# Performance work log

Hardware: AMD Instinct MI355X
Metric: run time of the kernel (lower is better)

Reference implementation:

```python
import math
import jax, jax.numpy as jnp
from jax import lax
import numpy as np

D_MODEL = 2048
BATCH = 2
SEQ = 4096
DEPTH = 1

GRID_W = 64
CTX_LEN = 256
N_ADA = 9
D_FF = 5632
SSM_WIDTH = 1024
SSM_GROUP = 16
SSM_GROUPS = SSM_WIDTH // SSM_GROUP
SSM_STATE = 64
RET_HEADS = 8
RET_DK = 128
RET_DV = 256
RET_QK_WIDTH = RET_HEADS * RET_DK
RET_V_WIDTH = RET_HEADS * RET_DV
RET_CHUNK = 128
ROPE_BASE = 10000.0
NORM_EPS = 1e-6
MIX_SPLITS = (SSM_WIDTH, RET_QK_WIDTH, RET_QK_WIDTH, RET_V_WIDTH, RET_V_WIDTH, D_MODEL, D_MODEL)
MIX_IN_WIDTH = sum(MIX_SPLITS)


def rmsnorm(h, g):
    hf = h.astype(jnp.float32)
    hf = hf * lax.rsqrt(jnp.mean(hf * hf, axis=-1, keepdims=True) + NORM_EPS)
    return (hf * g.astype(jnp.float32)).astype(h.dtype)


def head_rmsnorm(o):
    of = o.astype(jnp.float32)
    return of * lax.rsqrt(jnp.mean(of * of, axis=-1, keepdims=True) + NORM_EPS)


def ada_pre(h, ada, i, g):
    return rmsnorm(h, g) * (1.0 + ada[:, :, 3 * i + 1]) + ada[:, :, 3 * i]


def ada_post(h, out, ada, i, g, res_w):
    return (h + res_w * ada[:, :, 3 * i + 2] * rmsnorm(out, g)).astype(h.dtype)


def swiglu(h, w_in, w_out):
    gt, up = jnp.split(h @ w_in, 2, axis=-1)
    return (jax.nn.silu(gt) * up) @ w_out


def _flip(t, axis, rev):
    return jnp.flip(t, axis=axis) if rev else t


def rope_1d(t, pos):
    half = t.shape[-1] // 2
    inv = ROPE_BASE ** (-jnp.arange(half, dtype=jnp.float32) / half)
    ang = pos.astype(jnp.float32)[:, None] * inv
    cos = jnp.cos(ang).astype(t.dtype)
    sin = jnp.sin(ang).astype(t.dtype)
    t1, t2 = t[..., :half], t[..., half:]
    return jnp.concatenate([t1 * cos - t2 * sin, t1 * sin + t2 * cos], axis=-1)


def rope_2d(t, row, col):
    half = t.shape[-1] // 2
    return jnp.concatenate([rope_1d(t[..., :half], row), rope_1d(t[..., half:], col)], axis=-1)


def split_heads(t, dh):
    b, l, _ = t.shape
    return t.reshape(b, l, -1, dh).transpose(0, 2, 1, 3)


def merge_heads(o):
    b, h, l, dh = o.shape
    return o.transpose(0, 2, 1, 3).reshape(b, l, h * dh)


def complex_affine_combine(e1, e2):
    a1r, a1i, b1r, b1i = e1
    a2r, a2i, b2r, b2i = e2
    ar = a2r * a1r - a2i * a1i
    ai = a2r * a1i + a2i * a1r
    br = a2r * b1r - a2i * b1i + b2r
    bi = a2r * b1i + a2i * b1r + b2i
    return ar, ai, br, bi


def s5_scan(u, lam_re, lam_im, log_step, b_re, b_im, c_re, c_im, h0_re, h0_im, with_output):
    f32 = jnp.float32
    lam_re, lam_im = lam_re.astype(f32), lam_im.astype(f32)
    b_re, b_im = b_re.astype(f32), b_im.astype(f32)
    step = jnp.exp(log_step.astype(f32))[:, None]
    mag = jnp.exp(lam_re * step)
    a_re, a_im = mag * jnp.cos(lam_im * step), mag * jnp.sin(lam_im * step)
    den = lam_re * lam_re + lam_im * lam_im
    num_re, num_im = a_re - 1.0, a_im
    k_re = (num_re * lam_re + num_im * lam_im) / den
    k_im = (num_im * lam_re - num_re * lam_im) / den
    bb_re = k_re[..., None] * b_re - k_im[..., None] * b_im
    bb_im = k_re[..., None] * b_im + k_im[..., None] * b_re
    x_re = jnp.einsum('blgc,gpc->lbgp', u, bb_re)
    x_im = jnp.einsum('blgc,gpc->lbgp', u, bb_im)
    x_re = x_re.at[0].add(a_re * h0_re - a_im * h0_im)
    x_im = x_im.at[0].add(a_re * h0_im + a_im * h0_re)
    seq_len = u.shape[1]
    ar = jnp.broadcast_to(a_re, (seq_len, 1) + a_re.shape)
    ai = jnp.broadcast_to(a_im, (seq_len, 1) + a_im.shape)
    _, _, h_re, h_im = lax.associative_scan(complex_affine_combine, (ar, ai, x_re, x_im), axis=0)
    final = (h_re[-1], h_im[-1])
    if not with_output:
        return None, final
    y = (jnp.einsum('lbgp,gcp->blgc', h_re, c_re.astype(f32))
         - jnp.einsum('lbgp,gcp->blgc', h_im, c_im.astype(f32)))
    return y, final


def retention_chunked(q, k, v, log_gamma, s0, strict, with_output):
    b, h, seq_len, dk = k.shape
    dv = v.shape[-1]
    n = seq_len // RET_CHUNK
    kc = k.reshape(b, h, n, RET_CHUNK, dk)
    vc = v.reshape(b, h, n, RET_CHUNK, dv)
    pos = jnp.arange(RET_CHUNK, dtype=jnp.float32)
    lg = log_gamma[:, None]
    w_end = jnp.exp(lg * (RET_CHUNK - 1.0 - pos))
    kv = jnp.einsum('bhncd,bhnce->nbhde', kc * w_end[None, :, None, :, None], vc)
    g_chunk = jnp.exp(log_gamma * RET_CHUNK)[None, :, None, None]

    def step(s, inc):
        return g_chunk * s + inc, s

    s_final, s_in = lax.scan(step, s0, kv)
    if not with_output:
        return None, s_final
    qc = q.reshape(b, h, n, RET_CHUNK, dk)
    diff = pos[:, None] - pos[None, :]
    mask = diff > 0 if strict else diff >= 0
    decay = jnp.where(mask, jnp.exp(lg[:, :, None] * jnp.where(mask, diff, 0.0)), 0.0)
    scores = jnp.einsum('bhnid,bhnjd->bhnij', qc, kc) * decay[None, :, None]
    o = jnp.einsum('bhnij,bhnje->bhnie', scores, vc)
    w_in = jnp.exp(lg * (pos + 1.0))
    o = o + jnp.einsum('bhnid,nbhde->bhnie', qc * w_in[None, :, None, :, None], s_in)
    return o.reshape(b, h, seq_len, dv), s_final


def merge_branches(y_ssm, o_ret, g, gs, gr, ssm_glu_w, ret_w_proj, mix_w_out):
    a = jax.nn.gelu(y_ssm)
    ga, gb = jnp.split(a @ ssm_glu_w, 2, axis=-1)
    ssm_branch = ga * jax.nn.sigmoid(gb)
    ret_branch = (jax.nn.silu(g) * o_ret) @ ret_w_proj
    merged = jax.nn.sigmoid(gs) * ssm_branch + jax.nn.sigmoid(gr) * ret_branch
    return merged @ mix_w_out


def token_mixer(u_x, u_c, w_in, lam_re, lam_im, log_step, b_re, b_im, c_re, c_im, d_skip,
                glu_w, decay_logit, ret_w_proj, w_out, with_ctx_out):
    f32 = jnp.float32
    b, seq_len, _ = u_x.shape
    ctx_len = u_c.shape[1]
    dt = u_x.dtype
    rows = seq_len // GRID_W
    row = jnp.repeat(jnp.arange(rows, dtype=jnp.int32), GRID_W)
    col = jnp.tile(jnp.arange(GRID_W, dtype=jnp.int32), rows)
    cuts = [int(v) for v in np.cumsum(MIX_SPLITS)[:-1]]
    s_x, q_x, k_x, v_x, g_x, gs_x, gr_x = jnp.split(u_x @ w_in, cuts, axis=-1)
    s_c, q_c, k_c, v_c, g_c, gs_c, gr_c = jnp.split(u_c @ w_in, cuts, axis=-1)

    us_x = s_x.astype(f32).reshape(b, seq_len, SSM_GROUPS, SSM_GROUP)
    us_c = s_c.astype(f32).reshape(b, ctx_len, SSM_GROUPS, SSM_GROUP)
    dg = d_skip.astype(f32).reshape(SSM_GROUPS, SSM_GROUP)
    y_x = dg * us_x
    y_c = dg * us_c
    h_zero = jnp.zeros((b, SSM_GROUPS, SSM_STATE), f32)
    for d in range(2):
        rev = d == 1
        prm = (lam_re[d], lam_im[d], log_step[d], b_re[d], b_im[d], c_re[d], c_im[d])
        yc_d, (hc_re, hc_im) = s5_scan(_flip(us_c, 1, rev), *prm, h_zero, h_zero, with_ctx_out)
        yx_d, _ = s5_scan(_flip(us_x, 1, rev), *prm, hc_re, hc_im, True)
        y_x = y_x + _flip(yx_d, 1, rev)
        if with_ctx_out:
            y_c = y_c + _flip(yc_d, 1, rev)

    q_scale = RET_DK ** -0.5
    qx = rope_2d(split_heads(q_x, RET_DK), row, col) * q_scale
    kx = rope_2d(split_heads(k_x, RET_DK), row, col)
    vx = split_heads(v_x, RET_DV)
    qc = split_heads(q_c, RET_DK) * q_scale
    kc = split_heads(k_c, RET_DK)
    vc = split_heads(v_c, RET_DV)
    log_gamma = jax.nn.log_sigmoid(decay_logit.astype(f32))
    s_zero = jnp.zeros((b, RET_HEADS, RET_DK, RET_DV), f32)
    ox_dirs = []
    oc_dirs = []
    for d in range(2):
        rev = d == 1
        oc_d, s_ctx = retention_chunked(_flip(qc, 2, rev), _flip(kc, 2, rev), _flip(vc, 2, rev),
                                        log_gamma[d], s_zero, rev, with_ctx_out)
        ox_d, _ = retention_chunked(_flip(qx, 2, rev), _flip(kx, 2, rev), _flip(vx, 2, rev),
                                    log_gamma[d], s_ctx, rev, True)
        ox_dirs.append(_flip(ox_d, 2, rev))
        if with_ctx_out:
            oc_dirs.append(_flip(oc_d, 2, rev))
    o_x = merge_heads(head_rmsnorm(ox_dirs[0] + ox_dirs[1])).astype(dt)

    out_x = merge_branches(y_x.reshape(b, seq_len, SSM_WIDTH).astype(dt), o_x, g_x, gs_x, gr_x,
                           glu_w, ret_w_proj, w_out)
    if not with_ctx_out:
        return out_x, None
    o_c = merge_heads(head_rmsnorm(oc_dirs[0] + oc_dirs[1])).astype(dt)
    out_c = merge_branches(y_c.reshape(b, ctx_len, SSM_WIDTH).astype(dt), o_c, g_c, gs_c, gr_c,
                           glu_w, ret_w_proj, w_out)
    return out_x, out_c


def setup_inputs(seed: int = 0) -> dict:
    key = jax.random.key(seed)
    ks = jax.random.split(key, 24)
    f32 = jnp.float32
    G, P, H = SSM_GROUPS, SSM_STATE, RET_HEADS

    def normal(k, shape, scale):
        return jax.random.normal(k, shape, f32) * scale

    n_idx = jnp.arange(P, dtype=f32)
    heads = jnp.arange(H, dtype=f32)
    decay_base = jnp.log(2.0 ** (5.0 + heads) - 1.0)
    return {
        "x": normal(ks[0], (BATCH, SEQ, D_MODEL), 1.0),
        "c": normal(ks[1], (BATCH, D_MODEL), 1.0),
        "ctx": normal(ks[2], (BATCH, CTX_LEN, D_MODEL), 1.0),
        "c_ctx": normal(ks[3], (D_MODEL,), 1.0),
        "ada_w": normal(ks[4], (DEPTH, D_MODEL, N_ADA * D_MODEL), 0.5 * D_MODEL ** -0.5),
        "ada_b": normal(ks[5], (DEPTH, N_ADA * D_MODEL), 0.02),
        "norm_g": 1.0 + normal(ks[6], (DEPTH, 6, D_MODEL), 0.02),
        "ffn_w_in": normal(ks[7], (DEPTH, 2, D_MODEL, 2 * D_FF), D_MODEL ** -0.5),
        "ffn_w_out": normal(ks[8], (DEPTH, 2, D_FF, D_MODEL), D_FF ** -0.5),
        "mix_w_in": normal(ks[9], (DEPTH, D_MODEL, MIX_IN_WIDTH), D_MODEL ** -0.5),
        "ssm_lam_re": -0.5 + normal(ks[10], (DEPTH, 2, G, P), 0.01),
        "ssm_lam_im": math.pi * n_idx + normal(ks[11], (DEPTH, 2, G, P), 0.01),
        "ssm_log_step": jax.random.uniform(ks[12], (DEPTH, 2, G), f32, math.log(1e-3), math.log(1e-1)),
        "ssm_b_re": normal(ks[13], (DEPTH, 2, G, P, SSM_GROUP), (2 * SSM_GROUP) ** -0.5),
        "ssm_b_im": normal(ks[14], (DEPTH, 2, G, P, SSM_GROUP), (2 * SSM_GROUP) ** -0.5),
        "ssm_c_re": normal(ks[15], (DEPTH, 2, G, SSM_GROUP, P), P ** -0.5),
        "ssm_c_im": normal(ks[16], (DEPTH, 2, G, SSM_GROUP, P), P ** -0.5),
        "ssm_d": normal(ks[17], (DEPTH, SSM_WIDTH), 1.0),
        "ssm_glu_w": normal(ks[18], (DEPTH, SSM_WIDTH, 2 * D_MODEL), SSM_WIDTH ** -0.5),
        "ret_decay_logit": decay_base + normal(ks[19], (DEPTH, 2, H), 0.05),
        "ret_w_proj": normal(ks[20], (DEPTH, RET_V_WIDTH, D_MODEL), RET_V_WIDTH ** -0.5),
        "mix_w_out": normal(ks[21], (DEPTH, D_MODEL, D_MODEL), D_MODEL ** -0.5),
    }


def reference(x, c, ctx, c_ctx, ada_w, ada_b, norm_g, ffn_w_in, ffn_w_out, mix_w_in,
              ssm_lam_re, ssm_lam_im, ssm_log_step, ssm_b_re, ssm_b_im, ssm_c_re, ssm_c_im,
              ssm_d, ssm_glu_w, ret_decay_logit, ret_w_proj, mix_w_out):
# ... rest of the reference not shown
```

## Files before the change

kernel.hip:

```cpp
#include <hip/hip_runtime.h>
#include <cstdio>
#include <cstdint>

#define GAS __attribute__((address_space(1)))
#define LAS __attribute__((address_space(3)))
typedef unsigned short bf16;
typedef unsigned v4u __attribute__((ext_vector_type(4)));
typedef unsigned v2u __attribute__((ext_vector_type(2)));
typedef float f32x4 __attribute__((ext_vector_type(4)));
typedef float f32x2 __attribute__((ext_vector_type(2)));
typedef short bf16x8 __attribute__((ext_vector_type(8)));
typedef short bf16x4 __attribute__((ext_vector_type(4)));

constexpr int D = 2048, NB = 2, SEQ = 4096, MX = NB * SEQ, LC = 256, MC = NB * LC, MT = MX + MC;
constexpr int DFF = 5632, NFF = 2 * DFF, SW = 1024, NMIX = 11264, NH = 8, DK = 128, DV = 256, CH = 128, NCH = SEQ / CH;
constexpr int NADA = 9 * D;
constexpr float EPS = 1e-6f;
constexpr int NWAVES = 8;

constexpr size_t MiB = 1u << 20;
constexpr size_t WS_CTL = 0, CTL_ZERO_BYTES = 1 * MiB;
constexpr size_t WS_W1T = 1 * MiB, WS_W2T = 45 * MiB, WS_WMT = 67 * MiB, WS_WGT = 115 * MiB, WS_WPT = 123 * MiB, WS_WOT = 131 * MiB, WS_W3T = 139 * MiB, WS_W4T = 183 * MiB;
constexpr size_t WS_ABUF = 205 * MiB;
constexpr size_t WS_HBUF = 239 * MiB;
constexpr size_t WS_OBUF = 335 * MiB;
constexpr size_t WS_US = 403 * MiB;
constexpr size_t WS_Q = 420 * MiB, WS_QF = 436 * MiB, WS_QB = 452 * MiB;
constexpr size_t WS_K = 468 * MiB;
constexpr size_t WS_KFT = 484 * MiB, WS_KBT = 500 * MiB, WS_KFTC = 516 * MiB, WS_KBTC = 517 * MiB;
constexpr size_t WS_VT = 518 * MiB, WS_VTC = 550 * MiB;
constexpr size_t WS_YF = 552 * MiB;
constexpr size_t WS_S5WE = WS_YF, WS_S5WY1 = WS_YF + 8 * MiB, WS_S5WY2 = WS_YF + 16 * MiB, WS_S5KT = WS_YF + 24 * MiB, WS_S5BRF = WS_YF + 26 * MiB, WS_S5APOW = WS_YF + 28 * MiB;
constexpr size_t WS_S5E = WS_ABUF, WS_S5ZH = WS_ABUF + 17 * MiB;
constexpr int S5_ROWS = 272;
constexpr size_t WS_AGLU = 584 * MiB;
constexpr size_t WS_TAB = 600 * MiB;
constexpr size_t WS_END = 602 * MiB;
constexpr size_t TAB_ROPE = 0, TAB_LG2 = 16384, TAB_AR = 32768, TAB_AI = 65536, TAB_END = 131072;
constexpr int CW_BAR = 4096;
constexpr size_t CTL_ADA = 65536;

#define RLX_AGENT __ATOMIC_RELAXED, __HIP_MEMORY_SCOPE_AGENT
#define LDS_WAIT() asm volatile("s_waitcnt lgkmcnt(0)" ::: "memory")
#define VM_WAIT() asm volatile("s_waitcnt vmcnt(0)" ::: "memory")

__device__ __forceinline__ unsigned f2bf(float f) { unsigned u = __builtin_bit_cast(unsigned, f); return (u + 0x7fffu + ((u >> 16) & 1u)) >> 16; }
__device__ __forceinline__ unsigned pk2(float lo, float hi) { return f2bf(lo) | (f2bf(hi) << 16); }
__device__ __forceinline__ unsigned cvt_pk_bf16(float lo, float hi) { unsigned r; asm volatile("v_cvt_pk_bf16_f32 %0, %1, %2" : "=v"(r) : "v"(lo), "v"(hi)); return r; }
__device__ __forceinline__ float bflo(unsigned w) { return __builtin_bit_cast(float, w << 16); }
__device__ __forceinline__ float bfhi(unsigned w) { return __builtin_bit_cast(float, w & 0xffff0000u); }
__device__ __forceinline__ float fast_sigmoid(float x) { return __builtin_amdgcn_rcpf(1.0f + __builtin_amdgcn_exp2f(-1.4426950408889634f * x)); }
__device__ __forceinline__ float fast_silu(float x) { return x * fast_sigmoid(x); }
__device__ __forceinline__ float gelu_tanh(float x) { const float u = 0.7978845608028654f * (x + 0.044715f * x * x * x); return x * fast_sigmoid(2.0f * u); }
__device__ __forceinline__ int lane_id() { return (int)__builtin_amdgcn_mbcnt_hi(~0u, __builtin_amdgcn_mbcnt_lo(~0u, 0u)); }
__device__ __forceinline__ float shfl_xor_l(float v, int mask, int lane) { return __builtin_bit_cast(float, __builtin_amdgcn_ds_bpermute((lane ^ mask) << 2, __builtin_bit_cast(int, v))); }
__device__ __forceinline__ float wave_sum(float v, int lane) {
#pragma unroll
    for (int o = 1; o < 64; o <<= 1) v += shfl_xor_l(v, o, lane);
    return v;
}

#define XB_TMO      128
#define XB_XCNT(j)  (256  + 64 * (j))
#define XB_XSUB(j)  (1280 + 64 * (j))
#define XB_XGEN(j)  (2304 + 64 * (j))
#define XB_TOP      3328
#define XB_TOPGEN   3392
#define XCD_BAR_WORDS 3456
#define XB_SPIN_CAP (1u << 18)
__device__ __forceinline__ unsigned xb_ld(unsigned* p)              { return __hip_atomic_load(p, __ATOMIC_RELAXED, __HIP_MEMORY_SCOPE_AGENT); }
__device__ __forceinline__ unsigned xb_add(unsigned* p, unsigned v) { return __hip_atomic_fetch_add(p, v, __ATOMIC_RELAXED, __HIP_MEMORY_SCOPE_AGENT); }
__device__ __forceinline__ unsigned xb_xcc_id() { return (unsigned)__builtin_amdgcn_s_getreg((3 << 11) | 20) & 0xFu; }
#define XB_SPIN(cond, bar) do { unsigned _sp = 0; while (cond) { __builtin_amdgcn_s_sleep(1); \
    if ((++_sp & 255u) == 0u) { if (xb_ld(&(bar)[XB_TMO])) break; if (_sp > XB_SPIN_CAP) { atomicAdd(&(bar)[XB_TMO], 1u); break; } } } } while (0)
struct XcdBarrier { unsigned* bar; unsigned x; volatile LAS unsigned* st; };
__device__ __forceinline__ XcdBarrier xcd_barrier_post(unsigned* bar, volatile LAS unsigned* st) {
    XcdBarrier b; b.bar = bar; b.x = xb_xcc_id(); b.st = st;
    if (threadIdx.x == 0) (void)xb_add(&bar[XB_XCNT(b.x)], 1u);
    return b;
}
__device__ __forceinline__ void xcd_barrier_complete(unsigned* bar, unsigned x, unsigned& nloc, unsigned& nx) {
    const unsigned G = gridDim.x * gridDim.y * gridDim.z;
// ... 417 lines not shown
    LAS unsigned char* lds; volatile LAS unsigned* MISC; unsigned* ctl;
    int wave, vcu, G;
    float* out; unsigned char* ws;
};
typedef const Args __attribute__((address_space(4)))* KArgsPtr;
__device__ __forceinline__ KArgsPtr kargs() { KArgsPtr p = (KArgsPtr)__builtin_amdgcn_kernarg_segment_ptr(); asm volatile("" : "+s"(p)); return p; }
#define FIN(k) ((const float*)kargs()->in[k])

__device__ __forceinline__ int map_pair(int n, int half) { const int h = n < half ? n : n - half, up = n >= half; return 256 * (h >> 7) + 128 * up + (h & 127); }
__device__ __forceinline__ int map_mix(int n) {
    if (n < 1024 || n >= 3072) return n;
    const int base = n & ~127, d = n & 127, p = d >> 6, e = d & 63, s = e >> 5, i = e & 31, t = 32 * p + i;
    return base + 32 * (t >> 4) + 8 * ((t >> 2) & 3) + 4 * s + (t & 3);
}
template <int MAPID>
__device__ __forceinline__ void transpose_item(const float* W, int ldw, int K, int nblk, bf16* WT, int row_off, int half, LAS float* scr, int item, int lane) {
    const int kb = item / nblk, nb = item % nblk, k0 = 64 * kb, n0 = 32 * nb;
    float wv[32];
#pragma unroll
    for (int i = 0; i < 32; ++i) wv[i] = W[(size_t)(k0 + 2 * i + (lane >> 5)) * ldw + n0 + (lane & 31)];
#pragma unroll
    for (int i = 0; i < 32; ++i) scr[(2 * i + (lane >> 5)) * 33 + (lane & 31)] = wv[i];
    LDS_WAIT(); asm volatile("" ::: "memory");
    const int c = lane & 7;
#pragma unroll
    for (int j = 0; j < 4; ++j) { const int n = (lane >> 3) + 8 * j; const LAS float* s = scr + (8 * c) * 33 + n;
        v4u o; o.x = pk2(s[0 * 33], s[1 * 33]); o.y = pk2(s[2 * 33], s[3 * 33]); o.z = pk2(s[4 * 33], s[5 * 33]); o.w = pk2(s[6 * 33], s[7 * 33]);
        const int nn = n0 + n; const int dr = MAPID == 0 ? nn : (MAPID == 1 ? map_pair(nn, half) : map_mix(nn));
        *(v4u*)(WT + (size_t)(row_off + dr) * K + k0 + 8 * c) = o; }
    LDS_WAIT(); asm volatile("" ::: "memory");
}
__device__ __forceinline__ void sincos_d(double x, double& s, double& c) {
    const double TWO_PI = 6.283185307179586476925286766559;
    x -= TWO_PI * __builtin_rint(x / TWO_PI);
    const double h = 0.125 * x, h2 = h * h;
    double sn = h * (1.0 + h2 * (-1.0 / 6 + h2 * (1.0 / 120 + h2 * (-1.0 / 5040 + h2 * (1.0 / 362880 + h2 * (-1.0 / 39916800 + h2 * (1.0 / 6227020800.0)))))));
    double cs = 1.0 + h2 * (-0.5 + h2 * (1.0 / 24 + h2 * (-1.0 / 720 + h2 * (1.0 / 40320 + h2 * (-1.0 / 3628800 + h2 * (1.0 / 479001600.0 + h2 * (-1.0 / 87178291200.0)))))));
#pragma unroll
    for (int k = 0; k < 3; ++k) { const double s2 = 2.0 * sn * cs, c2 = 1.0 - 2.0 * sn * sn; sn = s2; cs = c2; }
    s = sn; c = cs;
}
__device__ __forceinline__ double exp_d(double x) {
    const double y = x * (1.0 / 4096.0);
    double e = 1.0 + y * (1.0 + y * (0.5 + y * (1.0 / 6 + y * (1.0 / 24 + y * (1.0 / 120 + y * (1.0 / 720))))));
#pragma unroll
    for (int k = 0; k < 12; ++k) e = e * e;
    return e;
}
__device__ __forceinline__ double log1p_small_d(double z) {
    const double t = z / (2.0 + z), t2 = t * t;
    return 2.0 * t * (1.0 + t2 * (1.0 / 3 + t2 * (1.0 / 5 + t2 * (1.0 / 7 + t2 * (1.0 / 9 + t2 * (1.0 / 11))))));
}

__device__ __forceinline__ void phase_prologue(Frame& F0, const Args& args, const bool do_ada) {
    Frame& F = F0; int lane_ = lane_id(); asm volatile("" : "+v"(lane_));
    LAS float* scr = (LAS float*)(F.lds + F.wave * 16384);
    const int gw = F.vcu * NWAVES + F.wave, NGW = F.G * NWAVES;
    unsigned char* ws = F.ws;
    {
        const int gt = gw * 64 + lane_, NT = NGW * 64;
        unsigned char* tab = ws + WS_TAB;
        for (int idx = gt; idx < 2048; idx += NT) {
            const int pos = idx >> 5, i = idx & 31;
            const double inv = exp_d(-(double)i * (9.210340371976182736 / 32.0));
            double s, c; sincos_d((double)pos * inv, s, c);
            ((f32x2*)(tab + TAB_ROPE))[idx] = (f32x2){(float)c, (float)s};
        }
        for (int idx = gt; idx < 16; idx += NT) {
            const double x = (double)FIN(19)[idx];
            ((float*)(tab + TAB_LG2))[idx] = (float)(-log1p_small_d(exp_d(-x)) * 1.4426950408889634074);
        }
        for (int idx = gt; idx < 2 * 64 * 64; idx += NT) {
            const int dg = idx >> 6, p = idx & 63;
            const double lr = (double)FIN(10)[idx], li = (double)FIN(11)[idx], step = exp_d((double)FIN(12)[dg]);
            const double mag = exp_d(lr * step); double sn, cs; sincos_d(li * step, sn, cs);
            const double ar = mag * cs, ai = mag * sn, den = lr * lr + li * li, nr = ar - 1.0, ni = ai;
            const double kr = (nr * lr + ni * li) / den, ki = (ni * lr - nr * li) / den;
            ((float*)(tab + TAB_AR))[idx] = (float)ar; ((float*)(tab + TAB_AI))[idx] = (float)ai;
            { f32x2* apw = (f32x2*)(ws + WS_S5APOW) + (size_t)dg * 17 * 64 + p; double pr = 1.0, pi = 0.0;
              for (int k = 0; k < 17; ++k) { apw[k * 64] = (f32x2){(float)pr, (float)pi}; const double t = pr * ar - pi * ai; pi = pr * ai + pi * ar; pr = t; } }
            float* brf = (float*)(ws + WS_S5BRF) + (size_t)idx * 32;
            const float* bre = FIN(13) + (size_t)idx * 16; const float* bim = FIN(14) + (size_t)idx * 16;
            for (int c = 0; c < 16; ++c) { const double br = (double)bre[c], bi = (double)bim[c];
                brf[2 * c] = (float)(kr * br - ki * bi); brf[2 * c + 1] = (float)(kr * bi + ki * br); }
        }
    }
    if (do_ada) {
        float* ADA = (float*)(ws + WS_CTL + CTL_ADA);
        const float* aw = FIN(4);
        for (int it = gw; it < 16 * 72; it += NGW) {
            const int kc = it / 72, cb = it % 72, k0 = kc * 128, col = cb * 256 + 4 * lane_;
            for (int i = lane_; i < 384; i += 64) { const int v = i >> 7, k = i & 127; const float x = v == 0 ? FIN(1)[k0 + k] : (v == 1 ? FIN(1)[D + k0 + k] : FIN(3)[k0 + k]); scr[i] = x / (1.0f + __expf(-x)); }
            LDS_WAIT(); asm volatile("" ::: "memory");
            f32x4 a0 = {0.f, 0.f, 0.f, 0.f}, a1 = a0, a2 = a0;
#pragma unroll 8
            for (int k = 0; k < 128; ++k) { const f32x4 w = *(const f32x4*)(aw + (size_t)(k0 + k) * NADA + col); a0 += w * scr[k]; a1 += w * scr[128 + k]; a2 += w * scr[256 + k]; }
#pragma unroll
            for (int j = 0; j < 4; ++j) { __hip_atomic_fetch_add(ADA + col + j, a0[j], RLX_AGENT); __hip_atomic_fetch_add(ADA + NADA + col + j, a1[j], RLX_AGENT); __hip_atomic_fetch_add(ADA + 2 * NADA + col + j, a2[j], RLX_AGENT); }
            LDS_WAIT(); asm volatile("" ::: "memory");
        }
    }
    {
        constexpr int I1 = (D / 64) * (NFF / 32), I2 = (DFF / 64) * (D / 32), IM = (D / 64) * (NMIX / 32), IK = (D / 64) * (1024 / 32), IG = (SW / 64) * (2 * D / 32), IP = (D / 64) * (D / 32);
        constexpr int NITEMS = 2 * I1 + 2 * I2 + IM + IG + 2 * IP;
        for (int it = gw; it < NITEMS; it += NGW) {
            int r = it;
            if (r < I2) { transpose_item<0>(FIN(8) + (size_t)DFF * D, D, DFF, D / 32, (bf16*)(ws + WS_W4T), 0, 0, scr, r, lane_); continue; } r -= I2;
            if (r < I1) { transpose_item<1>(FIN(7) + (size_t)D * NFF, NFF, D, NFF / 32, (bf16*)(ws + WS_W3T), 0, DFF, scr, r, lane_); continue; } r -= I1;
            if (r < IP) { transpose_item<0>(FIN(21), D, D, D / 32, (bf16*)(ws + WS_WOT), 0, 0, scr, r, lane_); continue; } r -= IP;
            if (r < IP) { transpose_item<0>(FIN(20), D, D, D / 32, (bf16*)(ws + WS_WPT), 0, 0, scr, r, lane_); continue; } r -= IP;
            if (r < IG) { transpose_item<1>(FIN(18), 2 * D, SW, 2 * D / 32, (bf16*)(ws + WS_WGT), 0, D, scr, r, lane_); continue; } r -= IG;
            if (r < IM) { transpose_item<2>(FIN(9), NMIX, D, NMIX / 32, (bf16*)(ws + WS_WMT), 0, 0, scr, r, lane_); continue; } r -= IM;
            if (r < I2) { transpose_item<0>(FIN(8), D, DFF, D / 32, (bf16*)(ws + WS_W2T), 0, 0, scr, r, lane_); continue; } r -= I2;
            transpose_item<1>(FIN(7), NFF, D, NFF / 32, (bf16*)(ws + WS_W1T), 0, DFF, scr, r, lane_);
        }
    }
}

template <int MODE>
__device__ __forceinline__ void phase_rows(Frame& F0, const Args& args) {
    Frame& F = F0; int lane_ = lane_id(); asm volatile("" : "+v"(lane_));
    const int gw = F.vcu * NWAVES + F.wave, NGW = F.G * NWAVES;
    const float* ADA = (const float*)(F.ws + WS_CTL + CTL_ADA);
    const float* adab = FIN(5); const float* ng = FIN(6);
    const bf16* O = (const bf16*)(F.ws + WS_OBUF);
    bf16* A = (bf16*)(F.ws + WS_ABUF);
    const int nrows = (MODE <= 1) ? MT : MX;
    for (int r = gw; r < nrows; r += NGW) {
        const int av = r < MX ? (r >> 12) : 2;
        const float* ada = ADA + (size_t)av * NADA;
        f32x4 h[8];
        const float* hsrc = (MODE <= 1) ? (r < MX ? FIN(0) + (size_t)r * D : FIN(2) + (size_t)(r - MX) * D) : F.out + (size_t)r * D;
#pragma unroll
        for (int j = 0; j < 8; ++j) h[j] = *(const f32x4*)(hsrc + 256 * j + 4 * lane_);
        if (MODE >= 1) {
            constexpr int ipost = MODE - 1;
            const float resw = (MODE == 2) ? 1.0f : 0.5f;
            f32x4 o[8]; float ss = 0.f;
#pragma unroll
            for (int j = 0; j < 8; ++j) {
                if (MODE == 1 && r >= MX) { const float* sl = (const float*)(F.ws + WS_SLAB) + (size_t)(r - MX) * D + 256 * j + 4 * lane_; f32x4 a = *(const f32x4*)sl;
#pragma unroll
                    for (int s = 1; s < CTX_SPLIT; ++s) a += *(const f32x4*)(sl + (size_t)s * MC * D);
                    o[j] = a; }
                else { const v2u t = *(const v2u*)(O + (size_t)r * D + 256 * j + 4 * lane_); o[j] = (f32x4){bflo(t.x), bfhi(t.x), bflo(t.y), bfhi(t.y)}; }
                ss += (o[j][0] * o[j][0] + o[j][1] * o[j][1]) + (o[j][2] * o[j][2] + o[j][3] * o[j][3]); }
            const float rstd = 1.0f / sqrtf(wave_sum(ss, lane_) * (1.0f / D) + EPS);
#pragma unroll
            for (int j = 0; j < 8; ++j) { const int c = 256 * j + 4 * lane_;
                const f32x4 gate = *(const f32x4*)(ada + (3 * ipost + 2) * D + c) + *(const f32x4*)(adab + (3 * ipost + 2) * D + c);
                const f32x4 g = *(const f32x4*)(ng + (2 * ipost + 1) * D + c);
                h[j] = h[j] + (resw * rstd) * (gate * (o[j] * g)); }
            if (r < MX) {
#pragma unroll
                for (int j = 0; j < 8; ++j) *(f32x4*)(F.out + (size_t)r * D + 256 * j + 4 * lane_) = h[j];
            }
        }
        if (MODE <= 2) {
            constexpr int ipre = MODE;
            float ss = 0.f;
#pragma unroll
            for (int j = 0; j < 8; ++j) ss += (h[j][0] * h[j][0] + h[j][1] * h[j][1]) + (h[j][2] * h[j][2] + h[j][3] * h[j][3]);
            const float rstd = 1.0f / sqrtf(wave_sum(ss, lane_) * (1.0f / D) + EPS);
#pragma unroll
            for (int j = 0; j < 8; ++j) { const int c = 256 * j + 4 * lane_;
                const f32x4 shift = *(const f32x4*)(ada + (3 * ipre) * D + c) + *(const f32x4*)(adab + (3 * ipre) * D + c);
                const f32x4 scale = *(const f32x4*)(ada + (3 * ipre + 1) * D + c) + *(const f32x4*)(adab + (3 * ipre + 1) * D + c);
                const f32x4 g = *(const f32x4*)(ng + (2 * ipre) * D + c);
                const f32x4 v = (h[j] * rstd) * g * (scale + 1.0f) + shift;
                v2u w; w.x = cvt_pk_bf16(v[0], v[1]); w.y = cvt_pk_bf16(v[2], v[3]);
                *(v2u*)(A + (size_t)r * D + c) = w; }
        }
    }
}

__device__ __forceinline__ void cpow_f(float ar, float ai, int k, float& pr, float& pi) {
    float rr = 1.f, ri = 0.f, br = ar, bi = ai;
#pragma unroll
    for (int bit = 0; bit < 5; ++bit) { if (k & (1 << bit)) { const float t = rr * br - ri * bi; ri = rr * bi + ri * br; rr = t; } const float t2 = br * br - bi * bi; bi = 2.f * br * bi; br = t2; }
    pr = rr; pi = ri;
}
__device__ __forceinline__ void s5_tables1(Frame& F, const Args& args) {
    int lane_ = lane_id(); asm volatile("" : "+v"(lane_));
    const int gt = (F.vcu * NWAVES + F.wave) * 64 + lane_, NT = F.G * NWAVES * 64;
    const f32x2* APW = (const f32x2*)(F.ws + WS_S5APOW);
    const float* BRF = (const float*)(F.ws + WS_S5BRF);
    const float* cre = FIN(15); const float* cim = FIN(16);
    float* KT = (float*)(F.ws + WS_S5KT); bf16* WE = (bf16*)(F.ws + WS_S5WE); bf16* WY2 = (bf16*)(F.ws + WS_S5WY2);
    for (int idx = gt; idx < 64 * 2 * 16 * 16 * 4; idx += NT) {
        const int c4 = idx & 3, c = (idx >> 2) & 15, k = (idx >> 6) & 15, dir = (idx >> 10) & 1, g = idx >> 11, dg = dir * 64 + g;
        const f32x2* ap = APW + (size_t)(dg * 17 + k) * 64; const float* cr = cre + (dg * 16 + c) * 64; const float* ci = cim + (dg * 16 + c) * 64;
        const float* br = BRF + (size_t)dg * 64 * 32 + c4 * 8;
        f32x4 acc = {0.f, 0.f, 0.f, 0.f};
#pragma unroll 8
        for (int p = 0; p < 64; ++p) {
            const f32x2 a = ap[p]; const float Cr = cr[p], Ci = ci[p], Gr = Cr * a[0] - Ci * a[1], Gi = Cr * a[1] + Ci * a[0];
            const f32x4 b0 = *(const f32x4*)(br + p * 32), b1 = *(const f32x4*)(br + p * 32 + 4);
            acc[0] += Gr * b0[0] - Gi * b0[1]; acc[1] += Gr * b0[2] - Gi * b0[3]; acc[2] += Gr * b1[0] - Gi * b1[1]; acc[3] += Gr * b1[2] - Gi * b1[3];
        }
        *(f32x4*)(KT + ((size_t)((g * 2 + dir) * 16 + k) * 16 + c) * 16 + c4 * 4) = acc;
    }
    for (int idx = gt; idx < 64 * 256 * 16; idx += NT) {
        const int s = idx & 15, r = (idx >> 4) & 255, g = idx >> 12, dir = r >> 7, part = (r >> 6) & 1, p = r & 63, dg = dir * 64 + g;
        const f32x2 a = APW[(size_t)(dg * 17 + (dir ? s : 15 - s)) * 64 + p]; const float pr = a[0], pi = a[1];
        const f32x4* b4 = (const f32x4*)(BRF + (size_t)(dg * 64 + p) * 32);
        float v[16];
#pragma unroll
        for (int j = 0; j < 8; ++j) { const f32x4 q = b4[j]; v[2 * j] = part ? (pr * q[1] + pi * q[0]) : (pr * q[0] - pi * q[1]); v[2 * j + 1] = part ? (pr * q[3] + pi * q[2]) : (pr * q[2] - pi * q[3]); }
// ... 130 lines not shown
        const int tid = w * 64 + lane, fr = lane & 15, fq = lane >> 4;
        const int sl = unit & 7, dir = (unit >> 3) & 1, h = (unit >> 4) & 7, b = unit >> 7;
        const float gC = __builtin_amdgcn_exp2f((float)CH * lg2[dir * 8 + h]);
        const int bh = b * NH + h;
        const bf16* kT = KNL; const bf16* kTc = KNC;
        const int prow = tid >> 4, pc = tid & 15;
        float kw[4];
#pragma unroll
        for (int i_ = 0; i_ < 4; ++i_) { const int j = prow + 32 * i_; kw[i_] = __builtin_amdgcn_exp2f((float)(dir ? j : CH - 1 - j) * lg2[dir * 8 + h]); }
        f32x4 st[2] = {{0.f, 0.f, 0.f, 0.f}, {0.f, 0.f, 0.f, 0.f}};
#define RS_ISSUE(k, R) do { if ((k) < 34) { const bf16* kb_; const bf16* vb_; int ls_; \
            if ((k) < 2) { const int cc_ = dir ? (1 - (k)) : (k); ls_ = LC; kb_ = kTc + (size_t)(b * LC + cc_ * CH) * 1024 + h * DK; vb_ = VTC + (size_t)(bh * DV + 32 * sl) * LC + cc_ * CH; } \
            else { const int n_ = dir ? (33 - (k)) : ((k) - 2); ls_ = SEQ; kb_ = kT + (size_t)(b * SEQ + n_ * CH) * 1024 + h * DK; vb_ = VT + (size_t)(bh * DV + 32 * sl) * SEQ + n_ * CH; } \
            _Pragma("unroll") for (int i_ = 0; i_ < 4; ++i_) R[i_] = *(const v4u*)(kb_ + (size_t)(prow + 32 * i_) * 1024 + pc * 8);     \
            R[4] = *(const v4u*)(vb_ + (size_t)prow * ls_ + pc * 8); } } while (0)
#define RS_STEP(k, R) do { LAS bf16* buf_ = (LAS bf16*)(F.lds + ((k) & 1) * RS_BUF); \
            _Pragma("unroll") for (int i_ = 0; i_ < 4; ++i_) { const v4u r_ = R[i_]; const float w_ = kw[i_]; v4u s_; \
                s_.x = cvt_pk_bf16(bflo(r_.x) * w_, bfhi(r_.x) * w_); s_.y = cvt_pk_bf16(bflo(r_.y) * w_, bfhi(r_.y) * w_); s_.z = cvt_pk_bf16(bflo(r_.z) * w_, bfhi(r_.z) * w_); s_.w = cvt_pk_bf16(bflo(r_.w) * w_, bfhi(r_.w) * w_); \
                *(LAS v4u*)(buf_ + (prow + 32 * i_) * RS_PITCH + pc * 8) = s_; } \
            *(LAS v4u*)(buf_ + (128 + prow) * RS_PITCH + pc * 8) = R[4]; } while (0)
#define RS_COMP(k) do { const LAS bf16* buf_ = (const LAS bf16*)(F.lds + ((k) & 1) * RS_BUF); \
            const int n_ = (k) < 2 ? -1 : (dir ? (33 - (k)) : ((k) - 2)); \
            if (n_ >= 0) { _Pragma("unroll") for (int et = 0; et < 2; ++et) { v2u o; o.x = cvt_pk_bf16(st[et][0], st[et][1]); o.y = cvt_pk_bf16(st[et][2], st[et][3]); \
                *(v2u*)(SIN + ((((size_t)(bh * 2 + dir) * NCH + n_) * DV + 32 * sl + 16 * et + fr) * DK + 16 * w + 4 * fq)) = o; } } \
            bf16x8 kf_[4];                         \
            { const unsigned ta_ = (unsigned)(size_t)buf_ + (unsigned)((8 * fq + (fr >> 2)) * (RS_PITCH * 2) + (16 * w + 4 * (fr & 3)) * 2); v2u t0_, t1_, t2_, t3_, t4_, t5_, t6_, t7_; \
              asm volatile("ds_read_b64_tr_b16 %0, %8\n\tds_read_b64_tr_b16 %1, %8 offset:1088\n\tds_read_b64_tr_b16 %2, %8 offset:8704\n\tds_read_b64_tr_b16 %3, %8 offset:9792\n\t" \
                           "ds_read_b64_tr_b16 %4, %8 offset:17408\n\tds_read_b64_tr_b16 %5, %8 offset:18496\n\tds_read_b64_tr_b16 %6, %8 offset:26112\n\tds_read_b64_tr_b16 %7, %8 offset:27200\n\ts_waitcnt lgkmcnt(0)" \
                           : "=&v"(t0_), "=&v"(t1_), "=&v"(t2_), "=&v"(t3_), "=&v"(t4_), "=&v"(t5_), "=&v"(t6_), "=&v"(t7_) : "v"(ta_) : "memory"); \
              kf_[0] = __builtin_bit_cast(bf16x8, (v4u){t0_.x, t0_.y, t1_.x, t1_.y}); kf_[1] = __builtin_bit_cast(bf16x8, (v4u){t2_.x, t2_.y, t3_.x, t3_.y}); \
              kf_[2] = __builtin_bit_cast(bf16x8, (v4u){t4_.x, t4_.y, t5_.x, t5_.y}); kf_[3] = __builtin_bit_cast(bf16x8, (v4u){t6_.x, t6_.y, t7_.x, t7_.y}); } \
            _Pragma("unroll") for (int et = 0; et < 2; ++et) { f32x4 kv = {0.f, 0.f, 0.f, 0.f}; \
                _Pragma("unroll") for (int ks = 0; ks < 4; ++ks) { const bf16x8 vf_ = *(const LAS bf16x8*)(buf_ + (128 + 16 * et + fr) * RS_PITCH + 32 * ks + 8 * fq); kv = __builtin_amdgcn_mfma_f32_16x16x32_bf16(kf_[ks], vf_, kv, 0, 0, 0); } \
                st[et] = st[et] * gC + kv; } } while (0)
        v4u RA[5], RB[5], RC[5];
        RS_ISSUE(0, RA); RS_ISSUE(1, RB);
        for (int k = 0; k < 34; k += 3) {
            RS_ISSUE(k + 2, RC);
            RS_STEP(k, RA); __syncthreads(); RS_COMP(k);
            RS_ISSUE(k + 3, RA);
            if (k + 1 < 34) { RS_STEP(k + 1, RB); __syncthreads(); RS_COMP(k + 1); }
            RS_ISSUE(k + 4, RB);
            if (k + 2 < 34) { RS_STEP(k + 2, RC); __syncthreads(); RS_COMP(k + 2); }
        }
        __syncthreads();
#undef RS_ISSUE
#undef RS_STEP
#undef RS_COMP
    }
}

constexpr int RO_PITCH = 136;
constexpr int RO_SLOT = 256 * RO_PITCH * 2;
__device__ __forceinline__ void phase_rout(Frame& F) {
    const bf16* Q = (const bf16*)(F.ws + WS_Q);
    const bf16* KN = (const bf16*)(F.ws + WS_K); const bf16* VT = (const bf16*)(F.ws + WS_VT);
    const bf16* SIN = (const bf16*)(F.ws + WS_OBUF);
    bf16* SG = (bf16*)(F.ws + WS_HBUF);
    const float* lg2 = (const float*)(F.ws + WS_TAB + TAB_LG2);
    LAS bf16* SA = (LAS bf16*)F.lds; LAS bf16* SB = (LAS bf16*)(F.lds + RO_SLOT);
    const int lane0 = lane_id();
    const int w = F.wave;
    for (int unit = F.vcu; unit < NB * NH * NCH; unit += F.G) {
        int lane = lane0; asm volatile("" : "+v"(lane));
        const int tid = w * 64 + lane, fr = lane & 15, fq = lane >> 4;
        const int n = unit & 31, h = (unit >> 5) & 7, b = unit >> 8, bh = b * NH + h;
        const float lgf = lg2[h], lgb = lg2[8 + h];
        const int tok0 = b * SEQ + n * CH;
        const int i = 16 * w + fr;
        const size_t qoff = (size_t)(tok0 + i) * 1024 + h * DK;
        {
            v4u kr[4], vr[8];
#pragma unroll
            for (int it = 0; it < 4; ++it) { const int q = tid + 512 * it, j = q >> 4, pc = q & 15; kr[it] = *(const v4u*)(KN + (size_t)(tok0 + j) * 1024 + h * DK + pc * 8); }
#pragma unroll
            for (int it = 0; it < 8; ++it) { const int q = tid + 512 * it, e = q >> 4, pc = q & 15; vr[it] = *(const v4u*)(VT + ((size_t)(bh * DV + e)) * SEQ + n * CH + pc * 8); }
#pragma unroll
            for (int it = 0; it < 4; ++it) { const int q = tid + 512 * it, j = q >> 4, pc = q & 15; *(LAS v4u*)(SB + j * RO_PITCH + pc * 8) = kr[it]; }
#pragma unroll
            for (int it = 0; it < 8; ++it) { const int q = tid + 512 * it, e = q >> 4, pc = q & 15; *(LAS v4u*)(SA + e * RO_PITCH + pc * 8) = vr[it]; }
        }
        bf16x8 qf[4];
#pragma unroll
        for (int ks = 0; ks < 4; ++ks) qf[ks] = *(const bf16x8*)(Q + qoff + 32 * ks + 8 * fq);
        __syncthreads();
        f32x4 sc[8];
#pragma unroll
        for (int jt = 0; jt < 8; ++jt) {
            f32x4 a = {0.f, 0.f, 0.f, 0.f};
#pragma unroll
            for (int ks = 0; ks < 4; ++ks) { const bf16x8 kf = *(const LAS bf16x8*)(SB + (16 * jt + fr) * RO_PITCH + 32 * ks + 8 * fq); a = __builtin_amdgcn_mfma_f32_16x16x32_bf16(kf, qf[ks], a, 0, 0, 0); }
#pragma unroll
            for (int r = 0; r < 4; ++r) { const int j = 16 * jt + 4 * fq + r, df = i - j; a[r] *= df >= 0 ? __builtin_amdgcn_exp2f((float)df * lgf) : __builtin_amdgcn_exp2f((float)(-df) * lgb); }
            sc[jt] = a;
        }
        f32x4 o[16];
#pragma unroll
        for (int et = 0; et < 16; ++et) o[et] = (f32x4){0.f, 0.f, 0.f, 0.f};
#pragma unroll
        for (int ks = 0; ks < 4; ++ks) {
            v4u pw; pw.x = cvt_pk_bf16(sc[2 * ks][0], sc[2 * ks][1]); pw.y = cvt_pk_bf16(sc[2 * ks][2], sc[2 * ks][3]); pw.z = cvt_pk_bf16(sc[2 * ks + 1][0], sc[2 * ks + 1][1]); pw.w = cvt_pk_bf16(sc[2 * ks + 1][2], sc[2 * ks + 1][3]);
            const bf16x8 pf = __builtin_bit_cast(bf16x8, pw);
#pragma unroll
            for (int et = 0; et < 16; ++et) {
                const LAS bf16* vp = SA + (16 * et + fr) * RO_PITCH + 32 * ks + 4 * fq;
                const v2u lo = *(const LAS v2u*)vp, hi2 = *(const LAS v2u*)(vp + 16);
                v4u vw; vw.x = lo.x; vw.y = lo.y; vw.z = hi2.x; vw.w = hi2.y;
                o[et] = __builtin_amdgcn_mfma_f32_16x16x32_bf16(__builtin_bit_cast(bf16x8, vw), pf, o[et], 0, 0, 0);
            }
        }
        __syncthreads();
        {
            const bf16* sf = SIN + (((size_t)(bh * 2 + 0) * NCH + n) * DV) * DK; const bf16* sb = SIN + (((size_t)(bh * 2 + 1) * NCH + n) * DV) * DK;
            v4u fr_[8], br_[8];
#pragma unroll
            for (int it = 0; it < 8; ++it) { const int q = tid + 512 * it; fr_[it] = *(const v4u*)(sf + (size_t)q * 8); br_[it] = *(const v4u*)(sb + (size_t)q * 8); }
// ... 21 lines not shown
        for (int et = 0; et < 16; ++et) ss += (o[et][0] * o[et][0] + o[et][1] * o[et][1]) + (o[et][2] * o[et][2] + o[et][3] * o[et][3]);
        ss += shfl_xor_l(ss, 16, lane); ss += shfl_xor_l(ss, 32, lane);
        const float rinv = 1.0f / sqrtf(ss * (1.0f / DV) + EPS);
        bf16* gp = SG + (size_t)(tok0 + i) * D + h * DV + 4 * fq;
#pragma unroll
        for (int et = 0; et < 16; ++et) { const v2u gg = *(const v2u*)(gp + 16 * et);
            v2u ow; ow.x = cvt_pk_bf16(o[et][0] * rinv * bflo(gg.x), o[et][1] * rinv * bfhi(gg.x)); ow.y = cvt_pk_bf16(o[et][2] * rinv * bflo(gg.y), o[et][3] * rinv * bfhi(gg.y));
            *(v2u*)(gp + 16 * et) = ow; }
        __syncthreads();
    }
}

__global__ void __launch_bounds__(NWAVES * 64, 2) fwd_megakernel(Args args) {
    extern __shared__ __attribute__((aligned(16))) unsigned char lds[];
    Frame F;
    F.lds = (LAS unsigned char*)lds;
    F.MISC = (volatile LAS unsigned*)(F.lds + MISC_OFF);
    F.wave = __builtin_amdgcn_readfirstlane((int)threadIdx.x >> 6);
    F.G = gridDim.x; { const int bx = blockIdx.x; F.vcu = (F.G % 8 == 0) ? (bx % 8) * (F.G / 8) + bx / 8 : bx; }
    F.out = kargs()->out; F.ws = kargs()->ws; F.ctl = (unsigned*)(F.ws + WS_CTL);
    for (int u = (int)threadIdx.x; u < (LDS_BYTES - LDSCTL_OFF) / 4; u += NWAVES * 64) ((LAS unsigned*)(F.lds + LDSCTL_OFF))[u] = 0u;
    __syncthreads();
    XcdBarrier bar = xcd_barrier_post(F.ctl + CW_BAR, F.MISC + 8);
    unsigned char* ws = F.ws;
    const int G = F.G, cid = (int)blockIdx.x;
#define GRID_BAR() xcd_barrier(bar)

#ifndef PHM
#define PHM 0xFFFFF
#endif
#define PH(k) ((PHM >> (k)) & 1)
#ifndef REPM
#define REPM 0
#endif
#define NREP(k) (1 + ((REPM >> (k)) & 1))
#if PH(0)
    phase_prologue(F, args, true);
#if NREP(0) > 1
    phase_prologue(F, args, false);
#endif
#endif
    GRID_BAR();
#if PH(1)
    phase_rows<0>(F, args);
    s5_tables1(F, args);
#endif
    GRID_BAR();
#if PH(2)
    {
        pg8::GridOrder S; S.init(ws + WS_ABUF, ws + WS_W1T, D, MT / 256, NFF / 256, G, cid);
        EpiSwiGLU E{(bf16*)(ws + WS_HBUF)};
        pg8::gemm_phase(F.lds, D, S, E, F.wave);
    }
#if NREP(2) > 1
    {
        pg8::GridOrder S; S.init(ws + WS_ABUF, ws + WS_W1T, D, MT / 256, NFF / 256, G, cid);
        EpiSwiGLU E{(bf16*)(ws + WS_HBUF)};
        pg8::gemm_phase(F.lds, D, S, E, F.wave);
    }
#endif
#endif
    GRID_BAR();
#if PH(3)
    {
        Ffn1DownOrder S{(const char*)(ws + WS_HBUF), (const char*)(ws + WS_W2T), G, cid};
        EpiFfn1Down E{(bf16*)(ws + WS_OBUF), (float*)(ws + WS_SLAB)};
        pg8::gemm_phase(F.lds, DFF, S, E, F.wave);
    }
#if NREP(3) > 1
    {
        pg8::GridOrder S; S.init(ws + WS_HBUF, ws + WS_W2T, DFF, MT / 256, D / 256, G, cid);
        EpiO16 E{(bf16*)(ws + WS_OBUF), D};
        pg8::gemm_phase(F.lds, DFF, S, E, F.wave);
    }
#endif
#endif
    GRID_BAR();
#if PH(4)
    phase_rows<1>(F, args);
    s5_tables2(F, args);
#endif
    GRID_BAR();
#if PH(5)
    {
        MixOrder S{(const char*)(ws + WS_ABUF), (const char*)(ws + WS_WMT), G, cid};
        EpiMix E{ws};
        pg8::gemm_phase(F.lds, D, S, E, F.wave);
    }
#if NREP(5) > 1
    {
        MixOrder S{(const char*)(ws + WS_ABUF), (const char*)(ws + WS_WMT), G, cid};
        EpiMix E{ws};
        pg8::gemm_phase(F.lds, D, S, E, F.wave);
    }
#endif
#endif
    GRID_BAR();
#if PH(6)
    phase_rstate(F);
#if NREP(6) > 1
    phase_rstate(F);
#endif
#endif
#if PH(7)
    {
        S5EOrder S{(const char*)(ws + WS_US), (const char*)(ws + WS_S5WE), G, cid};
        EpiS5E E{(bf16*)(ws + WS_S5E)};
        pg8::gemm_phase(F.lds, 256, S, E, F.wave);
    }
#endif
    GRID_BAR();
#if PH(8)
    {
        int tid_ = F.wave * 64 + lane_id(); asm volatile("" : "+v"(tid_));
        for (int bg = cid; bg < NB * 64; bg += G) { s5_scan_unit(F, bg, 0, tid_); s5_scan_unit(F, bg, 1, tid_); }
        asm volatile("s_waitcnt vmcnt(0)" ::: "memory"); __syncthreads();
        S5YOrder S{(const char*)(ws + WS_US), (const char*)(ws + WS_S5ZH), (const char*)(ws + WS_S5WY1), (const char*)(ws + WS_S5WY2), G, cid};
        EpiS5Y E{(bf16*)(ws + WS_AGLU)};
        pg8::gemm_phase(F.lds, 256, S, E, F.wave);
    }
    phase_rout(F);
#endif
    GRID_BAR();
#if PH(9)
    {
        pg8::GridOrder S; S.init(ws + WS_AGLU, ws + WS_WGT, SW, MX / 256, 2 * D / 256, G, cid);
        EpiGLU E{(const bf16*)(ws + WS_HBUF + 32 * MiB), (bf16*)(ws + WS_Q)};
        pg8::gemm_phase(F.lds, SW, S, E, F.wave);
    }
#if NREP(9) > 1
    {
        pg8::GridOrder S; S.init(ws + WS_AGLU, ws + WS_WGT, SW, MX / 256, 2 * D / 256, G, cid);
        EpiGLU E{(const bf16*)(ws + WS_HBUF + 32 * MiB), (bf16*)(ws + WS_Q)};
        pg8::gemm_phase(F.lds, SW, S, E, F.wave);
    }
#endif
#endif
    GRID_BAR();
#if PH(10)
    {
        pg8::GridOrder S; S.init(ws + WS_HBUF, ws + WS_WPT, D, MX / 256, D / 256, G, cid);
        EpiMerge E{(const bf16*)(ws + WS_HBUF + 64 * MiB), (bf16*)(ws + WS_Q)};
        pg8::gemm_phase(F.lds, D, S, E, F.wave);
    }
#if NREP(10) > 1
    {
        pg8::GridOrder S; S.init(ws + WS_HBUF, ws + WS_WPT, D, MX / 256, D / 256, G, cid);
        EpiMerge E{(const bf16*)(ws + WS_HBUF + 64 * MiB), (bf16*)(ws + WS_Q)};
        pg8::gemm_phase(F.lds, D, S, E, F.wave);
    }
#endif
#endif
    GRID_BAR();
#if PH(11)
    {
        pg8::GridOrder S; S.init(ws + WS_Q, ws + WS_WOT, D, MX / 256, D / 256, G, cid);
        EpiO16 E{(bf16*)(ws + WS_OBUF), D};
        pg8::gemm_phase(F.lds, D, S, E, F.wave);
    }
#if NREP(11) > 1
    {
        pg8::GridOrder S; S.init(ws + WS_Q, ws + WS_WOT, D, MX / 256, D / 256, G, cid);
        EpiO16 E{(bf16*)(ws + WS_OBUF), D};
        pg8::gemm_phase(F.lds, D, S, E, F.wave);
    }
#endif
#endif
    GRID_BAR();
#if PH(12)
    phase_rows<2>(F, args);
#if NREP(12) > 1
    phase_rows<2>(F, args);
#endif
#endif
// ... 59 lines not shown
```

Baseline: 1.940 ms.

## Overlap weight transposes with GEMM tails, bf16 residual stream, rebalance retention units

When the grid has 256 CUs, part of the prologue's weight transpose/convert work is moved out of the prologue and into the idle tail CUs of later GEMM phases: FFN1 up, FFN1 down, and the mixer projection. Weights needed later (mixer/GLU/proj/out and FFN2) are converted while earlier GEMMs run, which shortens the serial prologue. The intermediate residual stream between row phases is now stored as bf16 in a workspace buffer instead of fp32 in the output, halving its traffic. This rounds the residual to bf16 mid-layer, a precision risk. Retention output units are also reassigned so the first 128 CUs take one unit and the rest take three, presumably to balance against the S5 work done earlier in the same phase.

```diff
diff --git a/kernel.hip b/kernel.hip
--- a/kernel.hip
+++ b/kernel.hip
@@ -28,6 +28,7 @@
 constexpr size_t WS_Q = 420 * MiB, WS_QF = 436 * MiB, WS_QB = 452 * MiB;
 constexpr size_t WS_K = 468 * MiB;
 constexpr size_t WS_KFT = 484 * MiB, WS_KBT = 500 * MiB, WS_KFTC = 516 * MiB, WS_KBTC = 517 * MiB;
+constexpr size_t WS_STREAM = WS_KFT;
 constexpr size_t WS_VT = 518 * MiB, WS_VTC = 550 * MiB;
 constexpr size_t WS_YF = 552 * MiB;
 constexpr size_t WS_S5WE = WS_YF, WS_S5WY1 = WS_YF + 8 * MiB, WS_S5WY2 = WS_YF + 16 * MiB, WS_S5KT = WS_YF + 24 * MiB, WS_S5BRF = WS_YF + 26 * MiB, WS_S5APOW = WS_YF + 28 * MiB;
@@ -551,6 +552,31 @@
     return 2.0 * t * (1.0 + t2 * (1.0 / 3 + t2 * (1.0 / 5 + t2 * (1.0 / 7 + t2 * (1.0 / 9 + t2 * (1.0 / 11))))));
 }
 
+constexpr int CV_I1 = (D / 64) * (NFF / 32), CV_I2 = (DFF / 64) * (D / 32), CV_IM = (D / 64) * (NMIX / 32), CV_IG = (SW / 64) * (2 * D / 32), CV_IP = (D / 64) * (D / 32);
+constexpr int CV_N0 = CV_I1 + CV_I2, CV_N1 = CV_IM + CV_IG + 2 * CV_IP, CV_N2 = CV_I1 + CV_I2;
+constexpr int CV_G1_CUS = 40, CV_G2_CUS = 192, CV_G3_CUS = 96;
+constexpr int CV_L1_G1 = CV_G1_CUS * NWAVES * 12, CV_L1_G2 = CV_G2_CUS * NWAVES * 7, CV_L2_G3 = CV_G3_CUS * NWAVES * 14;
+static_assert(CV_L1_G1 + CV_L1_G2 <= CV_N1 && CV_L2_G3 <= CV_N2, "conversion split");
+__device__ __forceinline__ void conv_item(unsigned char* ws, int list, int r, LAS float* scr, int lane_) {
+    if (list == 0) {
+        if (r < CV_I1) { transpose_item<1>(FIN(7), NFF, D, NFF / 32, (bf16*)(ws + WS_W1T), 0, DFF, scr, r, lane_); return; } r -= CV_I1;
+        transpose_item<0>(FIN(8), D, DFF, D / 32, (bf16*)(ws + WS_W2T), 0, 0, scr, r, lane_);
+    } else if (list == 1) {
+        if (r < CV_IM) { transpose_item<2>(FIN(9), NMIX, D, NMIX / 32, (bf16*)(ws + WS_WMT), 0, 0, scr, r, lane_); return; } r -= CV_IM;
+        if (r < CV_IG) { transpose_item<1>(FIN(18), 2 * D, SW, 2 * D / 32, (bf16*)(ws + WS_WGT), 0, D, scr, r, lane_); return; } r -= CV_IG;
+        if (r < CV_IP) { transpose_item<0>(FIN(20), D, D, D / 32, (bf16*)(ws + WS_WPT), 0, 0, scr, r, lane_); return; } r -= CV_IP;
+        transpose_item<0>(FIN(21), D, D, D / 32, (bf16*)(ws + WS_WOT), 0, 0, scr, r, lane_);
+    } else {
+        if (r < CV_I1) { transpose_item<1>(FIN(7) + (size_t)D * NFF, NFF, D, NFF / 32, (bf16*)(ws + WS_W3T), 0, DFF, scr, r, lane_); return; } r -= CV_I1;
+        transpose_item<0>(FIN(8) + (size_t)DFF * D, D, DFF, D / 32, (bf16*)(ws + WS_W4T), 0, 0, scr, r, lane_);
+    }
+}
+__device__ __forceinline__ void conv_range(Frame& F, int list, int begin, int end, int wi, int nw) {
+    int lane_ = lane_id(); asm volatile("" : "+v"(lane_));
+    LAS float* scr = (LAS float*)(F.lds + F.wave * 16384);
+    for (int it = begin + wi; it < end; it += nw) conv_item(F.ws, list, it, scr, lane_);
+}
+
 __device__ __forceinline__ void phase_prologue(Frame& F0, const Args& args, const bool do_ada) {
     Frame& F = F0; int lane_ = lane_id(); asm volatile("" : "+v"(lane_));
     LAS float* scr = (LAS float*)(F.lds + F.wave * 16384);
@@ -600,18 +626,13 @@
         }
     }
     {
-        constexpr int I1 = (D / 64) * (NFF / 32), I2 = (DFF / 64) * (D / 32), IM = (D / 64) * (NMIX / 32), IK = (D / 64) * (1024 / 32), IG = (SW / 64) * (2 * D / 32), IP = (D / 64) * (D / 32);
-        constexpr int NITEMS = 2 * I1 + 2 * I2 + IM + IG + 2 * IP;
-        for (int it = gw; it < NITEMS; it += NGW) {
-            int r = it;
-            if (r < I2) { transpose_item<0>(FIN(8) + (size_t)DFF * D, D, DFF, D / 32, (bf16*)(ws + WS_W4T), 0, 0, scr, r, lane_); continue; } r -= I2;
-            if (r < I1) { transpose_item<1>(FIN(7) + (size_t)D * NFF, NFF, D, NFF / 32, (bf16*)(ws + WS_W3T), 0, DFF, scr, r, lane_); continue; } r -= I1;
-            if (r < IP) { transpose_item<0>(FIN(21), D, D, D / 32, (bf16*)(ws + WS_WOT), 0, 0, scr, r, lane_); continue; } r -= IP;
-            if (r < IP) { transpose_item<0>(FIN(20), D, D, D / 32, (bf16*)(ws + WS_WPT), 0, 0, scr, r, lane_); continue; } r -= IP;
-            if (r < IG) { transpose_item<1>(FIN(18), 2 * D, SW, 2 * D / 32, (bf16*)(ws + WS_WGT), 0, D, scr, r, lane_); continue; } r -= IG;
-            if (r < IM) { transpose_item<2>(FIN(9), NMIX, D, NMIX / 32, (bf16*)(ws + WS_WMT), 0, 0, scr, r, lane_); continue; } r -= IM;
-            if (r < I2) { transpose_item<0>(FIN(8), D, DFF, D / 32, (bf16*)(ws + WS_W2T), 0, 0, scr, r, lane_); continue; } r -= I2;
-            transpose_item<1>(FIN(7), NFF, D, NFF / 32, (bf16*)(ws + WS_W1T), 0, DFF, scr, r, lane_);
+        const bool tails = (F.G == 256);
+        const int b1 = tails ? CV_L1_G1 + CV_L1_G2 : 0, b2 = tails ? CV_L2_G3 : 0;
+        const int n0 = CV_N0, n1 = CV_N1 - b1, n2 = CV_N2 - b2;
+        for (int it = gw; it < n0 + n1 + n2; it += NGW) {
+            if (it < n2) conv_item(ws, 2, b2 + it, scr, lane_);
+            else if (it < n2 + n1) conv_item(ws, 1, b1 + it - n2, scr, lane_);
+            else conv_item(ws, 0, it - n2 - n1, scr, lane_);
         }
     }
 }
@@ -629,9 +650,12 @@
         const int av = r < MX ? (r >> 12) : 2;
         const float* ada = ADA + (size_t)av * NADA;
         f32x4 h[8];
-        const float* hsrc = (MODE <= 1) ? (r < MX ? FIN(0) + (size_t)r * D : FIN(2) + (size_t)(r - MX) * D) : F.out + (size_t)r * D;
-#pragma unroll
-        for (int j = 0; j < 8; ++j) h[j] = *(const f32x4*)(hsrc + 256 * j + 4 * lane_);
+        if (MODE <= 1) { const float* hsrc = r < MX ? FIN(0) + (size_t)r * D : FIN(2) + (size_t)(r - MX) * D;
+#pragma unroll
+            for (int j = 0; j < 8; ++j) h[j] = *(const f32x4*)(hsrc + 256 * j + 4 * lane_); }
+        else { const bf16* hsrc = (const bf16*)(F.ws + WS_STREAM) + (size_t)r * D;
+#pragma unroll
+            for (int j = 0; j < 8; ++j) { const v2u t = *(const v2u*)(hsrc + 256 * j + 4 * lane_); h[j] = (f32x4){bflo(t.x), bfhi(t.x), bflo(t.y), bfhi(t.y)}; } }
         if (MODE >= 1) {
             constexpr int ipost = MODE - 1;
             const float resw = (MODE == 2) ? 1.0f : 0.5f;
@@ -651,8 +675,15 @@
                 const f32x4 g = *(const f32x4*)(ng + (2 * ipost + 1) * D + c);
                 h[j] = h[j] + (resw * rstd) * (gate * (o[j] * g)); }
             if (r < MX) {
-#pragma unroll
-                for (int j = 0; j < 8; ++j) *(f32x4*)(F.out + (size_t)r * D + 256 * j + 4 * lane_) = h[j];
+                if (MODE == 3) {
+#pragma unroll
+                    for (int j = 0; j < 8; ++j) *(f32x4*)(F.out + (size_t)r * D + 256 * j + 4 * lane_) = h[j];
+                } else {
+                    bf16* so = (bf16*)(F.ws + WS_STREAM) + (size_t)r * D;
+#pragma unroll
+                    for (int j = 0; j < 8; ++j) { v2u w; w.x = cvt_pk_bf16(h[j][0], h[j][1]); w.y = cvt_pk_bf16(h[j][2], h[j][3]); *(v2u*)(so + 256 * j + 4 * lane_) = w;
+                        h[j] = (f32x4){bflo(w.x), bfhi(w.x), bflo(w.y), bfhi(w.y)}; }
+                }
             }
         }
         if (MODE <= 2) {
@@ -889,7 +920,7 @@
 
 constexpr int RO_PITCH = 136;
 constexpr int RO_SLOT = 256 * RO_PITCH * 2;
-__device__ __forceinline__ void phase_rout(Frame& F) {
+__device__ __forceinline__ void phase_rout(Frame& F, const int cid) {
     const bf16* Q = (const bf16*)(F.ws + WS_Q);
     const bf16* KN = (const bf16*)(F.ws + WS_K); const bf16* VT = (const bf16*)(F.ws + WS_VT);
     const bf16* SIN = (const bf16*)(F.ws + WS_OBUF);
@@ -898,7 +929,10 @@
     LAS bf16* SA = (LAS bf16*)F.lds; LAS bf16* SB = (LAS bf16*)(F.lds + RO_SLOT);
     const int lane0 = lane_id();
     const int w = F.wave;
-    for (int unit = F.vcu; unit < NB * NH * NCH; unit += F.G) {
+    const bool split13 = (F.G == 256);
+    const int ufirst = split13 ? (cid < 128 ? cid : 128 + (cid - 128) * 3) : F.vcu, ucount = split13 ? (cid < 128 ? 1 : 3) : (NB * NH * NCH - 1 - F.vcu) / F.G + 1, ustep = split13 ? 1 : F.G;
+    for (int ui = 0; ui < ucount; ++ui) {
+        const int unit = ufirst + ui * ustep;
         int lane = lane0; asm volatile("" : "+v"(lane));
         const int tid = w * 64 + lane, fr = lane & 15, fq = lane >> 4;
         const int n = unit & 31, h = (unit >> 5) & 7, b = unit >> 8, bh = b * NH + h;
@@ -1026,6 +1060,7 @@
         EpiSwiGLU E{(bf16*)(ws + WS_HBUF)};
         pg8::gemm_phase(F.lds, D, S, E, F.wave);
     }
+    if (G == 256 && cid >= 256 - CV_G1_CUS) conv_range(F, 1, 0, CV_L1_G1, (cid - (256 - CV_G1_CUS)) * NWAVES + F.wave, CV_G1_CUS * NWAVES);
 #if NREP(2) > 1
     {
         pg8::GridOrder S; S.init(ws + WS_ABUF, ws + WS_W1T, D, MT / 256, NFF / 256, G, cid);
@@ -1041,6 +1076,7 @@
         EpiFfn1Down E{(bf16*)(ws + WS_OBUF), (float*)(ws + WS_SLAB)};
         pg8::gemm_phase(F.lds, DFF, S, E, F.wave);
     }
+    if (G == 256 && cid >= 256 - CV_G2_CUS) conv_range(F, 1, CV_L1_G1, CV_L1_G1 + CV_L1_G2, (cid - (256 - CV_G2_CUS)) * NWAVES + F.wave, CV_G2_CUS * NWAVES);
 #if NREP(3) > 1
     {
         pg8::GridOrder S; S.init(ws + WS_HBUF, ws + WS_W2T, DFF, MT / 256, D / 256, G, cid);
@@ -1061,6 +1097,7 @@
         EpiMix E{ws};
         pg8::gemm_phase(F.lds, D, S, E, F.wave);
     }
+    if (G == 256 && cid >= 256 - CV_G3_CUS) conv_range(F, 2, 0, CV_L2_G3, (cid - (256 - CV_G3_CUS)) * NWAVES + F.wave, CV_G3_CUS * NWAVES);
 #if NREP(5) > 1
     {
         MixOrder S{(const char*)(ws + WS_ABUF), (const char*)(ws + WS_WMT), G, cid};
@@ -1093,7 +1130,7 @@
         EpiS5Y E{(bf16*)(ws + WS_AGLU)};
         pg8::gemm_phase(F.lds, 256, S, E, F.wave);
     }
-    phase_rout(F);
+    phase_rout(F, cid);
 #endif
     GRID_BAR();
 #if PH(9)
```

New measurement: 1.891 ms. 2.5% less time.
